# Kernel optimization log

Hardware: AMD Instinct MI355X
Metric: run time of the kernel (lower is better)

The kernel has to match this reference:

```python
import jax, jax.numpy as jnp
from jax import lax
import numpy as np

D_MODEL = 1024
BATCH = 8
SEQ = 2048
DEPTH = 2

SB_HEADS = 8
SB_HEAD_DIM = 64
SB_WIDTH = SB_HEADS * SB_HEAD_DIM
SB_BLOCK = 128
SSD_WIDTH = D_MODEL
SSD_HEAD_DIM = 64
SSD_HEADS = SSD_WIDTH // SSD_HEAD_DIM
SSD_GROUPS = 2
SSD_STATE = 64
SSD_CONV = 4
SSD_CHUNK = 128
SSD_CONV_CH = SSD_WIDTH + 2 * SSD_GROUPS * SSD_STATE
RW_HEAD_DIM = 64
RW_WIDTH = D_MODEL // 2
RW_HEADS = RW_WIDTH // RW_HEAD_DIM
RW_DECAY_RANK = 64
RW_ICLR_RANK = 64
N_BRANCH = 3
SB_COLS = 4 * SB_WIDTH
SSD_COLS = SSD_WIDTH + SSD_CONV_CH + SSD_HEADS
RW_COLS = 4 * RW_WIDTH + RW_DECAY_RANK + RW_ICLR_RANK
GATE_COLS = N_BRANCH * D_MODEL
N_IN = SB_COLS + SSD_COLS + RW_COLS + GATE_COLS
RMS_EPS = 1e-6
GN_EPS = 64e-5


def _split(x, sizes):
    idx = np.cumsum(sizes)[:-1].tolist()
    return jnp.split(x, idx, axis=-1)


def rms_norm(x, g):
    xf = x.astype(jnp.float32)
    y = xf * lax.rsqrt(jnp.mean(xf * xf, axis=-1, keepdims=True) + RMS_EPS)
    return (y * g.astype(jnp.float32)).astype(x.dtype)


def stick_breaking_attention(q, k, v):
    b, s, h, dh = q.shape
    scale = dh ** -0.5
    outs = []
    for i in range(s // SB_BLOCK):
        q0 = i * SB_BLOCK
        end = q0 + SB_BLOCK
        qb, kb, vb = q[:, q0:end], k[:, :end], v[:, :end]
        z = jnp.einsum('bqhd,bkhd->bhqk', qb, kb).astype(jnp.float32) * scale
        t_idx = q0 + jnp.arange(SB_BLOCK)
        s_idx = jnp.arange(end)
        mask = s_idx[None, :] < t_idx[:, None]
        log_beta = jax.nn.log_sigmoid(z)
        log_keep = jnp.where(mask, jax.nn.log_sigmoid(-z), 0.0)
        after = lax.cumsum(log_keep, axis=3, reverse=True) - log_keep
        att = jnp.where(mask, jnp.exp(log_beta + after), 0.0)
        outs.append(jnp.einsum('bhqk,bkhd->bqhd', att.astype(v.dtype), vb))
    return jnp.concatenate(outs, axis=1).reshape(b, s, h * dh)


def causal_depthwise_conv(x, w, bias):
    kw, ch = w.shape
    y = lax.conv_general_dilated(x, w[:, None, :], window_strides=(1,), padding=[(kw - 1, 0)],
                                 dimension_numbers=('NWC', 'WIO', 'NWC'), feature_group_count=ch)
    return y + bias


def segsum(a):
    t = a.shape[-1]
    rep = jnp.broadcast_to(a[..., None], a.shape + (t,))
    strict = jnp.tril(jnp.ones((t, t), dtype=bool), -1)
    cs = jnp.cumsum(jnp.where(strict, rep, 0), axis=-2)
    return jnp.where(jnp.tril(jnp.ones((t, t), dtype=bool)), cs, -jnp.inf)


def ssd_mixer(xbc_raw, dt_raw, conv_w, conv_b, dt_bias, a_log, d_skip):
    b, s, _ = xbc_raw.shape
    c, l, g = s // SSD_CHUNK, SSD_CHUNK, SSD_GROUPS
    j, p, n = SSD_HEADS // SSD_GROUPS, SSD_HEAD_DIM, SSD_STATE
    xbc = jax.nn.silu(causal_depthwise_conv(xbc_raw, conv_w, conv_b))
    xs, bm, cm = _split(xbc, [SSD_WIDTH, g * n, g * n])
    xs = xs.reshape(b, c, l, g, j, p)
    bm = bm.reshape(b, c, l, g, n)
    cm = cm.reshape(b, c, l, g, n)
    dt = jax.nn.softplus(dt_raw + dt_bias).reshape(b, c, l, g, j)
    a_head = -jnp.exp(a_log).reshape(g, j)
    da = jnp.moveaxis(dt * a_head, 2, -1)
    x_dt = xs * dt[..., None]
    a_cs = jnp.cumsum(da, axis=-1)
    decay_in = jnp.exp(segsum(da))
    cb = jnp.einsum('bclgn,bcsgn->bcgls', cm, bm)
    y_diag = jnp.einsum('bcgls,bcgjls,bcsgjp->bclgjp', cb, decay_in, x_dt)
    decay_states = jnp.exp(a_cs[..., -1:] - a_cs)
    states = jnp.einsum('bclgn,bcgjl,bclgjp->bcgjpn', bm, decay_states, x_dt)
    last = jnp.pad(jnp.moveaxis(a_cs[..., -1], 1, -1), [(0, 0), (0, 0), (0, 0), (1, 0)])
    decay_chunk = jnp.exp(segsum(last))
    states_p = jnp.concatenate([jnp.zeros_like(states[:, :1]), states], axis=1)
    new_states = jnp.einsum('bgjzc,bcgjpn->bzgjpn', decay_chunk, states_p)
    prev_states = new_states[:, :-1]
    y_off = jnp.einsum('bclgn,bcgjpn,bcgjl->bclgjp', cm, prev_states, jnp.exp(a_cs))
    y = y_diag + y_off + xs * d_skip.reshape(g, j)[:, :, None]
    return y.reshape(b, s, SSD_WIDTH)


def _rwkv7_step(state, inp):
    r_t, w_t, k_t, v_t, kk_t, a_t = inp
    sa = jnp.einsum('bhij,bhj->bhi', state, -kk_t)
    state = (state * w_t[:, :, None, :] + sa[..., None] * (kk_t * a_t)[:, :, None, :]
             + v_t[..., None] * k_t[:, :, None, :])
    y_t = jnp.einsum('bhij,bhj->bhi', state, r_t)
    return state, y_t


def rwkv7_mixer(slab, mu, w0, w_up, a0, a_up, k_k, k_a, r_k, ln_g, ln_b):
    b, s, _ = slab.shape
    hh, nn = RW_HEADS, RW_HEAD_DIM
    prev = jnp.pad(slab[:, :-1], [(0, 0), (1, 0), (0, 0)])
    mixed = slab + (prev - slab) * mu
    r, k, v, gate, w_lo, a_lo = _split(mixed, [RW_WIDTH] * 4 + [RW_DECAY_RANK, RW_ICLR_RANK])
    w = -jax.nn.softplus(-(w0 + jnp.tanh(w_lo) @ w_up)) - 0.5
    decay = jnp.exp(-jnp.exp(w.astype(jnp.float32)))
    a = jax.nn.sigmoid(a0 + a_lo @ a_up)
    kk = (k * k_k).reshape(b, s, hh, nn).astype(jnp.float32)
    kk = kk / jnp.maximum(jnp.sqrt(jnp.sum(kk * kk, axis=-1, keepdims=True)), 1e-12)
    k = k * (1 + (a - 1) * k_a)
    heads = lambda t: t.reshape(b, s, hh, nn).astype(jnp.float32)
    r4, k4, v4, a4, w4 = heads(r), heads(k), heads(v), heads(a), heads(decay)
    seq_first = lambda t: jnp.moveaxis(t, 1, 0)
    state0 = jnp.zeros((b, hh, nn, nn), jnp.float32)
    _, ys = lax.scan(_rwkv7_step, state0,
                     (seq_first(r4), seq_first(w4), seq_first(k4), seq_first(v4), seq_first(kk), seq_first(a4)))
    y = jnp.moveaxis(ys, 0, 1)
    mean = jnp.mean(y, axis=-1, keepdims=True)
    var = jnp.mean(jnp.square(y - mean), axis=-1, keepdims=True)
    y = ((y - mean) * lax.rsqrt(var + GN_EPS)).reshape(b, s, RW_WIDTH) * ln_g + ln_b
    bonus = jnp.sum(r4 * k4 * r_k, axis=-1, keepdims=True) * v4
    y = y + bonus.reshape(b, s, RW_WIDTH)
    return y.astype(slab.dtype), gate


def hybrid_layer(x, norm_g, w_in, conv_w, conv_b, dt_bias, a_log, d_skip, ssd_norm_g,
                 rw_mu, rw_w0, rw_w_up, rw_a0, rw_a_up, rw_k_k, rw_k_a, rw_r_k, rw_ln_g, rw_ln_b,
                 w_out_sb, w_out_ssd, w_out_rw, w_o):
    b, s, _ = x.shape
    h = rms_norm(x, norm_g)
    proj = h @ w_in
    sb_cols, ssd_cols, rw_cols, gate_cols = _split(proj, [SB_COLS, SSD_COLS, RW_COLS, GATE_COLS])
    q, k, v, sb_gate = _split(sb_cols, [SB_WIDTH] * 4)
    shp = (b, s, SB_HEADS, SB_HEAD_DIM)
    y_sb = stick_breaking_attention(q.reshape(shp), k.reshape(shp), v.reshape(shp)) * jax.nn.silu(sb_gate)
    z, xbc, dt_raw = _split(ssd_cols, [SSD_WIDTH, SSD_CONV_CH, SSD_HEADS])
    y_ssd = ssd_mixer(xbc, dt_raw, conv_w, conv_b, dt_bias, a_log, d_skip)
    y_ssd = rms_norm(y_ssd * jax.nn.silu(z), ssd_norm_g)
    y_rw, rw_gate = rwkv7_mixer(rw_cols, rw_mu, rw_w0, rw_w_up, rw_a0, rw_a_up, rw_k_k, rw_k_a,
                                rw_r_k, rw_ln_g, rw_ln_b)
    y_rw = y_rw * jax.nn.silu(rw_gate)
    g_sb, g_ssd, g_rw = _split(jax.nn.sigmoid(gate_cols), [D_MODEL] * N_BRANCH)
    merged = g_sb * (y_sb @ w_out_sb) + g_ssd * (y_ssd @ w_out_ssd) + g_rw * (y_rw @ w_out_rw)
    return x + merged @ w_o


def setup_inputs(seed: int = 0) -> dict:
    key = jax.random.key(seed)
    ks = jax.random.split(key, 24)
    f32 = jnp.float32
    nrm = lambda k, shp, sc: jax.random.normal(k, shp, f32) * sc
    dt0 = jnp.exp(jax.random.uniform(ks[5], (DEPTH, SSD_HEADS), f32, np.log(1e-3), np.log(1e-1)))
    return {
        "x": nrm(ks[0], (BATCH, SEQ, D_MODEL), 1.0),
        "norm_g": 1.0 + nrm(ks[1], (DEPTH, D_MODEL), 0.02),
        "w_in": nrm(ks[2], (DEPTH, D_MODEL, N_IN), D_MODEL ** -0.5),
        "conv_w": nrm(ks[3], (DEPTH, SSD_CONV, SSD_CONV_CH), SSD_CONV ** -0.5),
        "conv_b": nrm(ks[4], (DEPTH, SSD_CONV_CH), 0.02),
        "dt_bias": dt0 + jnp.log(-jnp.expm1(-dt0)),
        "a_log": jnp.log(jax.random.uniform(ks[6], (DEPTH, SSD_HEADS), f32, 1.0, 16.0)),
        "d_skip": 1.0 + nrm(ks[7], (DEPTH, SSD_HEADS), 0.02),
        "ssd_norm_g": 1.0 + nrm(ks[8], (DEPTH, SSD_WIDTH), 0.02),
        "rw_mu": jax.random.uniform(ks[9], (DEPTH, RW_COLS), f32, 0.0, 1.0),
        "rw_w0": jax.random.uniform(ks[10], (DEPTH, RW_WIDTH), f32, -6.0, -1.0),
        "rw_w_up": nrm(ks[11], (DEPTH, RW_DECAY_RANK, RW_WIDTH), 0.1),
        "rw_a0": nrm(ks[12], (DEPTH, RW_WIDTH), 0.1),
        "rw_a_up": nrm(ks[13], (DEPTH, RW_ICLR_RANK, RW_WIDTH), 0.1),
        "rw_k_k": 0.85 + nrm(ks[14], (DEPTH, RW_WIDTH), 0.02),
        "rw_k_a": 1.0 + nrm(ks[15], (DEPTH, RW_WIDTH), 0.02),
        "rw_r_k": nrm(ks[16], (DEPTH, RW_HEADS, RW_HEAD_DIM), 0.1),
        "rw_ln_g": 1.0 + nrm(ks[17], (DEPTH, RW_WIDTH), 0.02),
        "rw_ln_b": nrm(ks[18], (DEPTH, RW_WIDTH), 0.02),
        "w_out_sb": nrm(ks[19], (DEPTH, SB_WIDTH, D_MODEL), SB_WIDTH ** -0.5),
        "w_out_ssd": nrm(ks[20], (DEPTH, SSD_WIDTH, D_MODEL), SSD_WIDTH ** -0.5),
        "w_out_rw": nrm(ks[21], (DEPTH, RW_WIDTH, D_MODEL), RW_WIDTH ** -0.5),
        "w_o": nrm(ks[22], (DEPTH, D_MODEL, D_MODEL), D_MODEL ** -0.5),
        "final_g": 1.0 + nrm(ks[23], (D_MODEL,), 0.02),
    }


def reference(x, norm_g, w_in, conv_w, conv_b, dt_bias, a_log, d_skip, ssd_norm_g,
              rw_mu, rw_w0, rw_w_up, rw_a0, rw_a_up, rw_k_k, rw_k_a, rw_r_k, rw_ln_g, rw_ln_b,
              w_out_sb, w_out_ssd, w_out_rw, w_o, final_g):
    for i in range(DEPTH):
        x = hybrid_layer(x, norm_g[i], w_in[i], conv_w[i], conv_b[i], dt_bias[i], a_log[i], d_skip[i],
                         ssd_norm_g[i], rw_mu[i], rw_w0[i], rw_w_up[i], rw_a0[i], rw_a_up[i], rw_k_k[i],
                         rw_k_a[i], rw_r_k[i], rw_ln_g[i], rw_ln_b[i], w_out_sb[i], w_out_ssd[i],
                         w_out_rw[i], w_o[i])
    return rms_norm(x, final_g)
```

## Files before the change

### kernel.hip

```cpp
#include <hip/hip_runtime.h>
#include <hip/hip_cooperative_groups.h>
#include <cstdio>
namespace cg = cooperative_groups;

#define LAS __attribute__((address_space(3)))
typedef unsigned short bf16_t;
typedef short bf16x8 __attribute__((ext_vector_type(8)));
typedef float f32x4 __attribute__((ext_vector_type(4)));
typedef unsigned u32x4 __attribute__((ext_vector_type(4)));
typedef unsigned u32x2 __attribute__((ext_vector_type(2)));

constexpr int TOK = 16384, SEQ = 2048, DM = 1024, NIN = 9616;
constexpr int LDP = 7680;
constexpr int C_Q = 0, C_K = 512, C_V = 1024, C_SBG = 1536, C_Z = 2048, C_XBC = 3072, C_RW = 4352, C_DT = 6528, C_H = 6656;
constexpr int C_M = 0, C_G = 3072, C_YRW = 4352;
constexpr int R_GATE = 6656, R_SB = 9728, R_SSD = 10752, R_RWO = 11776, R_WO = 12800, WT_ROWS = 13824;
constexpr size_t OFF_P = 0, SZ_P = (size_t)TOK * LDP * 2;
constexpr size_t OFF_WT = OFF_P + SZ_P, SZ_WT = (size_t)WT_ROWS * 1024 * 2;
constexpr size_t OFF_YRAW = OFF_WT + SZ_WT, SZ_YRAW = (size_t)TOK * 512 * 2;
constexpr size_t OFF_SSQ = OFF_YRAW + SZ_YRAW, SZ_SSQ = (size_t)TOK * 32 * 4;
constexpr size_t OFF_RSTD = OFF_SSQ + SZ_SSQ, SZ_RSTD = (size_t)TOK * 4;
constexpr size_t OFF_BONUS = OFF_RSTD + SZ_RSTD, SZ_BONUS = (size_t)TOK * 8 * 4;
constexpr size_t OFF_BAR = OFF_BONUS + SZ_BONUS, SZ_BAR = 16384;
constexpr size_t OFF_BCC = OFF_BAR + SZ_BAR, SZ_BCC = (size_t)TOK * 256 * 2;
// ... 380 lines not shown
        u32x2 ov; ov.x = cvt_pk_bf16(o[ds][0] * siluf_(bf_lo(gv.x)), o[ds][1] * siluf_(bf_hi(gv.x))); ov.y = cvt_pk_bf16(o[ds][2] * siluf_(bf_lo(gv.y)), o[ds][3] * siluf_(bf_hi(gv.y)));
        *(u32x2*)gp = ov; }
    __syncthreads();
}

__device__ __forceinline__ void bc_prepass(const Params& p, int layer) {
    const bf16_t* P = (const bf16_t*)(p.ws + OFF_P); bf16_t* BCc = (bf16_t*)(p.ws + OFF_BCC);
    const float* cw = p.in[3] + (size_t)layer * 4 * 1280; const float* cb = p.in[4] + layer * 1280;
    const int gt = blockIdx.x * 512 + opaque_tid(), gs = gridDim.x * 512;
    const int c = (gt & 63) * 4, chn = 1024 + c;
    const f32x4 bias = *(const f32x4*)(cb + chn);
    f32x4 w[4];
#pragma unroll
    for (int k = 0; k < 4; ++k) w[k] = *(const f32x4*)(cw + k * 1280 + chn);
    for (int idx0 = gt; idx0 < TOK * 64; idx0 += 4 * gs) {
        u32x2 xv[4][4]; bool ok[4];
#pragma unroll
        for (int u = 0; u < 4; ++u) { const int idx = idx0 + u * gs; ok[u] = idx < TOK * 64; const int tok = ok[u] ? (idx >> 6) : 0; const int t = tok & (SEQ - 1);
            const bf16_t* xp = P + (size_t)tok * LDP + C_XBC + chn;
#pragma unroll
            for (int k = 0; k < 4; ++k) { const int ts = t - 3 + k; const unsigned xm = ts >= 0 ? 0xFFFFFFFFu : 0u;
                u32x2 x = *(const u32x2*)(xp + (ptrdiff_t)(ts >= 0 ? k - 3 : 0) * LDP); x.x &= xm; x.y &= xm; xv[u][k] = x; } }
#pragma unroll
        for (int u = 0; u < 4; ++u) { const int idx = idx0 + u * gs; const int tok = ok[u] ? (idx >> 6) : 0;
            f32x4 a = bias;
#pragma unroll
            for (int k = 0; k < 4; ++k) { a[0] += w[k][0] * bf_lo(xv[u][k].x); a[1] += w[k][1] * bf_hi(xv[u][k].x); a[2] += w[k][2] * bf_lo(xv[u][k].y); a[3] += w[k][3] * bf_hi(xv[u][k].y); }
            u32x2 o; o.x = cvt_pk_bf16(siluf_(a[0]), siluf_(a[1])); o.y = cvt_pk_bf16(siluf_(a[2]), siluf_(a[3]));
            if (ok[u]) *(u32x2*)(BCc + (size_t)tok * 256 + c) = o; }
    }
}

__device__ __forceinline__ void ssd_item(const Params& p, int layer, unsigned char* shm, int item) {
    const int ph = item & 1, hh = (item >> 1) & 15, b = item >> 5, grp = hh >> 3;
    bf16_t* P = (bf16_t*)(p.ws + OFF_P); float* SSQ = (float*)(p.ws + OFF_SSQ);
    const int tid = opaque_tid(), wave = tid >> 6, lane = tid & 63, lq = lane & 15, g = lane >> 4;
    const size_t rowbase = (size_t)b * SEQ;
    const float* cw = p.in[3] + (size_t)layer * 4 * 1280; const float* cb = p.in[4] + layer * 1280;
    const float dtb = p.in[5][layer * 16 + hh], Aneg = -__expf(p.in[6][layer * 16 + hh]), Dsk = p.in[7][layer * 16 + hh];
    float* XS = (float*)shm;
    float* YS = XS + 2048;
    float* DTs = YS + 2048;
    float* ACS = DTs + 64;
    bf16_t* Cb = (bf16_t*)(ACS + 64);
    bf16_t* Bb = Cb + 64 * 72;
    bf16_t* BT = Bb + 64 * 72;
    bf16_t* Mx = BT + 64 * 72;
    bf16_t* XT = Mx + 64 * 72;
    bf16_t* XwT = XT + 32 * 72;
    bf16_t* SbT = XwT + 32 * 72;
    f32x4 Sacc = (f32x4){0.f, 0.f, 0.f, 0.f};
    const bf16_t* BCc = (const bf16_t*)(p.ws + OFF_BCC);
    const int x_tt = tid >> 3, x_c = (tid & 7) * 4, x_chn = hh * 64 + ph * 32 + x_c;
    const int bc_q = tid & 7;
    const f32x4 xbias = *(const f32x4*)(cb + x_chn);
    f32x4 xw[4];
#pragma unroll
    for (int k = 0; k < 4; ++k) xw[k] = *(const f32x4*)(cw + k * 1280 + x_chn);
    u32x2 sx[4]; u32x4 bc0, bc1; bf16_t sdt = 0;
    auto ssd_load = [&](int tb) {
        const int t = tb + x_tt;
        const bf16_t* xp = P + (rowbase + t) * LDP + C_XBC + x_chn;
#pragma unroll
        for (int k = 0; k < 4; ++k) { const int ts = t - 3 + k; const unsigned xm = ts >= 0 ? 0xFFFFFFFFu : 0u;
            u32x2 xv = *(const u32x2*)(xp + (ptrdiff_t)(ts >= 0 ? k - 3 : 0) * LDP); xv.x &= xm; xv.y &= xm; sx[k] = xv; }
        const bf16_t* bp = BCc + (rowbase + t) * 256 + (bc_q < 4 ? grp * 64 + bc_q * 16 : 128 + grp * 64 + (bc_q - 4) * 16);
        bc0 = *(const u32x4*)bp; bc1 = *(const u32x4*)(bp + 8);
        if (tid < 64) sdt = P[(rowbase + tb + tid) * LDP + C_DT + hh];
    };
    ssd_load(0);
    for (int ch = 0; ch < SEQ / 64; ++ch) {
        const int t0 = ch * 64;
        __syncthreads();
        const int o_tt = tid >> 3, o_p4 = (tid & 7) * 4;
        bf16_t* zp = P + (rowbase + t0 + o_tt) * LDP + C_Z + hh * 64 + ph * 32 + o_p4;
        const u32x2 zv = *(const u32x2*)zp;
        { f32x4 a = xbias;
#pragma unroll
            for (int k = 0; k < 4; ++k) { a[0] += xw[k][0] * bf_lo(sx[k].x); a[1] += xw[k][1] * bf_hi(sx[k].x); a[2] += xw[k][2] * bf_lo(sx[k].y); a[3] += xw[k][3] * bf_hi(sx[k].y); }
            a[0] = siluf_(a[0]); a[1] = siluf_(a[1]); a[2] = siluf_(a[2]); a[3] = siluf_(a[3]);
            const unsigned q0 = cvt_pk_bf16(a[0], a[1]), q1 = cvt_pk_bf16(a[2], a[3]); const int tt = x_tt, c = x_c;
            *(f32x4*)(XS + tt * 32 + c) = a;
            XT[(c + 0) * 72 + tt] = (bf16_t)(q0 & 0xFFFF); XT[(c + 1) * 72 + tt] = (bf16_t)(q0 >> 16); XT[(c + 2) * 72 + tt] = (bf16_t)(q1 & 0xFFFF); XT[(c + 3) * 72 + tt] = (bf16_t)(q1 >> 16);
            if (bc_q < 4) { const int n = bc_q * 16; *(u32x4*)(Bb + tt * 72 + n) = bc0; *(u32x4*)(Bb + tt * 72 + n + 8) = bc1;
                const unsigned wv[8] = {bc0.x, bc0.y, bc0.z, bc0.w, bc1.x, bc1.y, bc1.z, bc1.w};
#pragma unroll
                for (int e = 0; e < 8; ++e) { BT[(n + 2 * e) * 72 + tt] = (bf16_t)(wv[e] & 0xFFFF); BT[(n + 2 * e + 1) * 72 + tt] = (bf16_t)(wv[e] >> 16); } }
            else { const int n = (bc_q - 4) * 16; *(u32x4*)(Cb + tt * 72 + n) = bc0; *(u32x4*)(Cb + tt * 72 + n + 8) = bc1; } }
        if (tid < 64) { const float dt = softplusf_(bf2f(sdt) + dtb); DTs[tid] = dt;
            float x = dt * Aneg;
#pragma unroll
            for (int o = 1; o < 64; o <<= 1) { const float v = __shfl_up(x, o); if (lane >= o) x += v; }
            ACS[tid] = x; }
        if (ch + 1 < SEQ / 64) ssd_load(t0 + 64);
        __syncthreads();
        const float acsL = ACS[63];
        { const int pp = tid >> 4, s4 = (tid & 15) * 4; float v[4];
#pragma unroll
            for (int e = 0; e < 4; ++e) { const int sidx = s4 + e; v[e] = XS[sidx * 32 + pp] * DTs[sidx] * __expf(acsL - ACS[sidx]); }
            *(u32x2*)(XwT + pp * 72 + s4) = (u32x2){cvt_pk_bf16(v[0], v[1]), cvt_pk_bf16(v[2], v[3])}; }
        { const int pi = wave >> 2, ni = wave & 3;
#pragma unroll
            for (int r = 0; r < 4; ++r) SbT[(16 * pi + 4 * g + r) * 72 + 16 * ni + lq] = (bf16_t)(cvt_pk_bf16(Sacc[r], 0.f) & 0xFFFF); }
        { const int ti = wave >> 1;
#pragma unroll
            for (int sj = 0; sj < 2; ++sj) { const int si = 2 * (wave & 1) + sj;
                f32x4 acc = (f32x4){0.f, 0.f, 0.f, 0.f};
                if (si <= ti) {
                    const bf16_t* ap = Cb + (16 * ti + lq) * 72 + 8 * g; const bf16_t* bp = Bb + (16 * si + lq) * 72 + 8 * g;
                    acc = __builtin_amdgcn_mfma_f32_16x16x32_bf16(*(const bf16x8*)ap, *(const bf16x8*)bp, acc, 0, 0, 0);
                    acc = __builtin_amdgcn_mfma_f32_16x16x32_bf16(*(const bf16x8*)(ap + 32), *(const bf16x8*)(bp + 32), acc, 0, 0, 0);
                }
                const int sidx = 16 * si + lq; const float as = ACS[sidx], ds = DTs[sidx];
#pragma unroll
                for (int r = 0; r < 4; ++r) { const int t = 16 * ti + 4 * g + r; const float val = (sidx <= t) ? acc[r] * __expf(ACS[t] - as) * ds : 0.f;
                    Mx[t * 72 + sidx] = (bf16_t)(cvt_pk_bf16(val, 0.f) & 0xFFFF); } } }
        __syncthreads();
        { const int ti = wave >> 1, pi = wave & 1;
            const bf16_t* ap = Mx + (16 * ti + lq) * 72 + 8 * g; const bf16_t* bp = XT + (16 * pi + lq) * 72 + 8 * g;
            const bf16_t* cp = Cb + (16 * ti + lq) * 72 + 8 * g; const bf16_t* sp = SbT + (16 * pi + lq) * 72 + 8 * g;
            f32x4 a1 = (f32x4){0.f, 0.f, 0.f, 0.f}, a2 = (f32x4){0.f, 0.f, 0.f, 0.f};
            a1 = __builtin_amdgcn_mfma_f32_16x16x32_bf16(*(const bf16x8*)ap, *(const bf16x8*)bp, a1, 0, 0, 0);
            a1 = __builtin_amdgcn_mfma_f32_16x16x32_bf16(*(const bf16x8*)(ap + 32), *(const bf16x8*)(bp + 32), a1, 0, 0, 0);
            a2 = __builtin_amdgcn_mfma_f32_16x16x32_bf16(*(const bf16x8*)cp, *(const bf16x8*)sp, a2, 0, 0, 0);
            a2 = __builtin_amdgcn_mfma_f32_16x16x32_bf16(*(const bf16x8*)(cp + 32), *(const bf16x8*)(sp + 32), a2, 0, 0, 0);
#pragma unroll
            for (int r = 0; r < 4; ++r) { const int t = 16 * ti + 4 * g + r, pc = 16 * pi + lq;
                YS[t * 32 + pc] = a1[r] + __expf(ACS[t]) * a2[r] + Dsk * XS[t * 32 + pc]; } }
        { const int pi = wave >> 2, ni = wave & 3; const float dl = __expf(acsL);
            Sacc = Sacc * dl;
            const bf16_t* ap = XwT + (16 * pi + lq) * 72 + 8 * g; const bf16_t* bp = BT + (16 * ni + lq) * 72 + 8 * g;
            Sacc = __builtin_amdgcn_mfma_f32_16x16x32_bf16(*(const bf16x8*)ap, *(const bf16x8*)bp, Sacc, 0, 0, 0);
            Sacc = __builtin_amdgcn_mfma_f32_16x16x32_bf16(*(const bf16x8*)(ap + 32), *(const bf16x8*)(bp + 32), Sacc, 0, 0, 0); }
        __syncthreads();
        { const int tt = o_tt, p4 = o_p4; const f32x4 y4 = *(const f32x4*)(YS + tt * 32 + p4);
            const float u0 = y4[0] * siluf_(bf_lo(zv.x)), u1 = y4[1] * siluf_(bf_hi(zv.x)), u2 = y4[2] * siluf_(bf_lo(zv.y)), u3 = y4[3] * siluf_(bf_hi(zv.y));
            u32x2 ov; ov.x = cvt_pk_bf16(u0, u1); ov.y = cvt_pk_bf16(u2, u3); *(u32x2*)zp = ov;
            float q = u0 * u0 + u1 * u1 + u2 * u2 + u3 * u3;
            q += __shfl_xor(q, 1); q += __shfl_xor(q, 2); q += __shfl_xor(q, 4);
            if ((tid & 7) == 0) SSQ[(rowbase + t0 + tt) * 32 + hh * 2 + ph] = q; }
    }
    __syncthreads();
}

__device__ __forceinline__ float fast_tanh(float x) { return 1.f - 2.f * __builtin_amdgcn_rcpf(1.f + __expf(2.f * x)); }
__device__ __forceinline__ void pbar4(LAS volatile unsigned* cnt, unsigned& tgt, int lane) {
    tgt += 4u;
    asm volatile("s_waitcnt lgkmcnt(0)" ::: "memory");
    if (lane == 0) __hip_atomic_fetch_add((LAS unsigned*)cnt, 1u, __ATOMIC_RELAXED, __HIP_MEMORY_SCOPE_WORKGROUP);
    while (*cnt < tgt) __builtin_amdgcn_s_sleep(1);
    asm volatile("" ::: "memory");
}
__device__ __forceinline__ void rwkv_item(const Params& p, int layer, unsigned char* shm, int item) {
    const int qtr = item & 3, h = (item >> 2) & 7, b = item >> 5;
    bf16_t* P = (bf16_t*)(p.ws + OFF_P); bf16_t* YRAW = (bf16_t*)(p.ws + OFF_YRAW); float* BONUS = (float*)(p.ws + OFF_BONUS);
    const int tid = opaque_tid(), wave = tid >> 6, lane = tid & 63, lq = lane & 15, g = lane >> 4;
    const size_t rowbase = (size_t)b * SEQ;
    const float* mu = p.in[9] + layer * 2176;
    const float* w0 = p.in[10] + layer * 512; const float* wup = p.in[11] + (size_t)layer * 64 * 512;
    const float* a0 = p.in[12] + layer * 512; const float* aup = p.in[13] + (size_t)layer * 64 * 512;
    const float* kkp = p.in[14] + layer * 512; const float* kap = p.in[15] + layer * 512; const float* rkp = p.in[16] + layer * 512;
    constexpr int SETF = 6 * 2048;
    float* SET0 = (float*)shm;
    float* AA = SET0 + 2 * SETF;
    float* Yb = AA + 2048;
    bf16_t* WLb = (bf16_t*)(Yb + 1024);
    bf16_t* ALb = WLb + 32 * 72;
    LAS volatile unsigned* pcnt = (LAS volatile unsigned*)((LAS unsigned char*)shm + (2 * SETF + 2048 + 1024) * 4 + 2 * 32 * 72 * 2);
    const int csub = wave & 3;
    bf16x8 bfr[2][2]; float lw0[2];
#pragma unroll
    for (int mat = 0; mat < 2; ++mat) { const float* up = (mat ? aup : wup) + h * 64 + csub * 16 + lq;
#pragma unroll
        for (int ks = 0; ks < 2; ++ks) { unsigned w[4];
#pragma unroll
            for (int e2 = 0; e2 < 4; ++e2) { const int m0 = 32 * ks + 8 * g + 2 * e2; w[e2] = cvt_pk_bf16(up[(size_t)m0 * 512], up[(size_t)(m0 + 1) * 512]); }
            u32x4 wv = (u32x4){w[0], w[1], w[2], w[3]}; bfr[mat][ks] = __builtin_bit_cast(bf16x8, wv); }
        lw0[mat] = (mat ? a0 : w0)[h * 64 + csub * 16 + lq]; }
    const int ej = (tid & 15) * 4;
    const f32x4 c_kk = *(const f32x4*)(kkp + h * 64 + ej), c_ka = *(const f32x4*)(kap + h * 64 + ej), c_rk = *(const f32x4*)(rkp + h * 64 + ej);
    const f32x4 mu_r = *(const f32x4*)(mu + h * 64 + ej), mu_k = *(const f32x4*)(mu + 512 + h * 64 + ej), mu_v = *(const f32x4*)(mu + 1024 + h * 64 + ej);
    const f32x4 mu_w = *(const f32x4*)(mu + 2048 + ej), mu_a = *(const f32x4*)(mu + 2112 + ej);
    float s0 = 0.f, s1 = 0.f, s2 = 0.f, s3 = 0.f;
    const int irow = qtr * 16 + (wave & 3) * 4 + g;
    unsigned ptgt = 0u;
    const int pm = tid - 256, e2t = pm >> 4;
    u32x2 cva[2][5], pva[2][5];
    auto rw_load = [&](int ch) {
#pragma unroll
        for (int ps = 0; ps < 2; ++ps) { const int tl = e2t + 16 * ps, t = ch * 32 + tl; const bf16_t* cur = P + (rowbase + t) * LDP + C_RW; const bool hp = t > 0; const bf16_t* prv = hp ? cur - LDP : cur;
#pragma unroll
            for (int i = 0; i < 5; ++i) { const int col = (i == 0 ? h * 64 : i == 1 ? 512 + h * 64 : i == 2 ? 1024 + h * 64 : i == 3 ? 2048 : 2112) + ej;
                cva[ps][i] = *(const u32x2*)(cur + col); pva[ps][i] = *(const u32x2*)(prv + col); } }
    };
    auto prep = [&](int ch, float* SET) {
        float* Rm = SET; float* Km = SET + 2048; float* Vm = SET + 4096; float* DEC = SET + 6144; float* KK = SET + 8192; float* BB = SET + 10240;
#pragma unroll
        for (int ps = 0; ps < 2; ++ps) { const int tl = e2t + 16 * ps, t = ch * 32 + tl; const unsigned pmask = t > 0 ? 0xFFFFFFFFu : 0u;
#pragma unroll
            for (int i = 0; i < 5; ++i) {
                const u32x2 cv = cva[ps][i]; u32x2 pv = pva[ps][i]; pv.x &= pmask; pv.y &= pmask;
                const f32x4 m4 = i == 0 ? mu_r : i == 1 ? mu_k : i == 2 ? mu_v : i == 3 ? mu_w : mu_a;
                float c[4] = {bf_lo(cv.x), bf_hi(cv.x), bf_lo(cv.y), bf_hi(cv.y)}; const float q[4] = {bf_lo(pv.x), bf_hi(pv.x), bf_lo(pv.y), bf_hi(pv.y)};
#pragma unroll
                for (int e = 0; e < 4; ++e) c[e] = c[e] + (q[e] - c[e]) * m4[e];
                if (i == 0) *(f32x4*)(Rm + tl * 64 + ej) = (f32x4){c[0], c[1], c[2], c[3]};
                else if (i == 1) *(f32x4*)(Km + tl * 64 + ej) = (f32x4){c[0], c[1], c[2], c[3]};
                else if (i == 2) *(f32x4*)(Vm + tl * 64 + ej) = (f32x4){c[0], c[1], c[2], c[3]};
                else if (i == 3) { u32x2 o; o.x = cvt_pk_bf16(fast_tanh(c[0]), fast_tanh(c[1])); o.y = cvt_pk_bf16(fast_tanh(c[2]), fast_tanh(c[3])); *(u32x2*)(WLb + tl * 72 + ej) = o; }
                else { u32x2 o; o.x = cvt_pk_bf16(c[0], c[1]); o.y = cvt_pk_bf16(c[2], c[3]); *(u32x2*)(ALb + tl * 72 + ej) = o; } } }
        if (ch + 1 < SEQ / 32) rw_load(ch + 1);
        pbar4(pcnt, ptgt, lane);
#pragma unroll
        for (int mat = 0; mat < 2; ++mat)
#pragma unroll
            for (int ts = 0; ts < 2; ++ts) { const bf16_t* ap = (mat ? ALb : WLb) + (16 * ts + lq) * 72 + 8 * g;
                const bf16x8 a0f = *(const bf16x8*)ap, a1f = *(const bf16x8*)(ap + 32);
                f32x4 c = (f32x4){0.f, 0.f, 0.f, 0.f};
                c = __builtin_amdgcn_mfma_f32_16x16x32_bf16(a0f, bfr[mat][0], c, 0, 0, 0);
                c = __builtin_amdgcn_mfma_f32_16x16x32_bf16(a1f, bfr[mat][1], c, 0, 0, 0);
#pragma unroll
                for (int r = 0; r < 4; ++r) { const int tt = 16 * ts + 4 * g + r; const float x = lw0[mat] + c[r];
                    if (mat == 0) DEC[tt * 64 + csub * 16 + lq] = __expf(-0.60653066f * sigmoidf_(x));
                    else AA[tt * 64 + csub * 16 + lq] = sigmoidf_(x); } }
        pbar4(pcnt, ptgt, lane);
#pragma unroll
        for (int ps = 0; ps < 2; ++ps) { const int tl = e2t + 16 * ps;
            const f32x4 k4 = *(const f32x4*)(Km + tl * 64 + ej), a4 = *(const f32x4*)(AA + tl * 64 + ej), r4 = *(const f32x4*)(Rm + tl * 64 + ej);
            f32x4 kr, kt; float ss = 0.f, bo = 0.f;
#pragma unroll
            for (int e = 0; e < 4; ++e) { kr[e] = k4[e] * c_kk[e]; ss += kr[e] * kr[e]; kt[e] = k4[e] * (1.f + (a4[e] - 1.f) * c_ka[e]); bo += r4[e] * kt[e] * c_rk[e]; }
            ss = allred16(ss); bo = allred16(bo);
            const float inv = __builtin_amdgcn_rsqf(fmaxf(ss, 1e-24f));
            f32x4 kk4, b4;
#pragma unroll
            for (int e = 0; e < 4; ++e) { kk4[e] = kr[e] * inv; b4[e] = kk4[e] * a4[e]; }
            *(f32x4*)(Km + tl * 64 + ej) = kt; *(f32x4*)(KK + tl * 64 + ej) = kk4; *(f32x4*)(BB + tl * 64 + ej) = b4;
            if (qtr == 0 && (tid & 15) == 0) BONUS[(rowbase + ch * 32 + tl) * 8 + h] = bo; }
    };
    auto yraw_store = [&](int ch) {
#pragma unroll
        for (int ps = 0; ps < 2; ++ps) { const int tl = e2t + 16 * ps, il = tid & 15;
            YRAW[(rowbase + ch * 32 + tl) * 512 + h * 64 + qtr * 16 + il] = (bf16_t)(cvt_pk_bf16(Yb[(ch & 1) * 512 + tl * 16 + il], 0.f) & 0xFFFF); }
    };
    if (tid == 0) *pcnt = 0u;
    __syncthreads();
    if (wave >= 4) { rw_load(0); prep(0, SET0); }
    for (int ch = 0; ch < SEQ / 32; ++ch) {
        __syncthreads();
        if (wave < 4) {
            const float* SET = SET0 + (ch & 1) * SETF;
            const float* Rm = SET; const float* Km = SET + 2048; const float* Vm = SET + 4096; const float* DEC = SET + 6144; const float* KK = SET + 8192; const float* BB = SET + 10240;
            float* Yw = Yb + (ch & 1) * 512;
#define RW_LOAD(W, K, KKv, Bv, Rv, V, tt_) do { W = *(const f32x4*)(DEC + (tt_) * 64 + lq * 4); K = *(const f32x4*)(Km + (tt_) * 64 + lq * 4); KKv = *(const f32x4*)(KK + (tt_) * 64 + lq * 4); \
        Bv = *(const f32x4*)(BB + (tt_) * 64 + lq * 4); Rv = *(const f32x4*)(Rm + (tt_) * 64 + lq * 4); V = Vm[(tt_) * 64 + irow]; } while (0)
#define RW_STEP(W, K, KKv, Bv, Rv, V, tt_) do { float sa = s0 * KKv[0] + s1 * KKv[1] + s2 * KKv[2] + s3 * KKv[3]; \
        const float u0 = s0 * W[0] + V * K[0], u1 = s1 * W[1] + V * K[1], u2 = s2 * W[2] + V * K[2], u3 = s3 * W[3] + V * K[3]; \
        sa = -allred16(sa); s0 = u0 + sa * Bv[0]; s1 = u1 + sa * Bv[1]; s2 = u2 + sa * Bv[2]; s3 = u3 + sa * Bv[3]; \
        float y = s0 * Rv[0] + s1 * Rv[1] + s2 * Rv[2] + s3 * Rv[3]; y = allred16(y); if (lq == 0) Yw[(tt_) * 16 + wave * 4 + g] = y; } while (0)
            f32x4 wA, kA, kkA, bA, rA, wB, kB, kkB, bB, rB; float vA, vB;
            RW_LOAD(wA, kA, kkA, bA, rA, vA, 0);
            for (int tt = 0; tt < 32; tt += 2) {
                RW_LOAD(wB, kB, kkB, bB, rB, vB, tt + 1);
                RW_STEP(wA, kA, kkA, bA, rA, vA, tt);
                const int t2 = (tt + 2 < 32) ? tt + 2 : 31;
                RW_LOAD(wA, kA, kkA, bA, rA, vA, t2);
                RW_STEP(wB, kB, kkB, bB, rB, vB, tt + 1);
            }
#undef RW_LOAD
#undef RW_STEP
        } else {
            if (ch > 0) yraw_store(ch - 1);
            if (ch + 1 < SEQ / 32) prep(ch + 1, SET0 + ((ch + 1) & 1) * SETF);
        }
    }
    __syncthreads();
    if (wave >= 4) yraw_store(SEQ / 32 - 1);
    __syncthreads();
}

__device__ __forceinline__ void rw_post(const Params& p, int layer) {
    bf16_t* P = (bf16_t*)(p.ws + OFF_P); const bf16_t* YRAW = (const bf16_t*)(p.ws + OFF_YRAW);
    const float* BONUS = (const float*)(p.ws + OFF_BONUS); const float* SSQ = (const float*)(p.ws + OFF_SSQ); float* RSTD = (float*)(p.ws + OFF_RSTD);
    const float* mu = p.in[9] + layer * 2176; const float* lng = p.in[17] + layer * 512; const float* lnb = p.in[18] + layer * 512;
    const int gt = blockIdx.x * 512 + opaque_tid(), gs = gridDim.x * 512;
    {
        const int c = (gt & 127) * 4, h = c >> 6;
        const f32x4 muv = *(const f32x4*)(mu + 1024 + c), mug = *(const f32x4*)(mu + 1536 + c);
        const f32x4 lg = *(const f32x4*)(lng + c), lb = *(const f32x4*)(lnb + c);
        for (int idx0 = gt; idx0 < TOK * 128; idx0 += 4 * gs) {
            u32x2 yv[4], vc[4], gc[4], vp[4], gp[4]; float bn[4]; unsigned pm[4]; bool ok[4];
#pragma unroll
            for (int u = 0; u < 4; ++u) { const int idx = idx0 + u * gs; ok[u] = idx < TOK * 128; const int tok = ok[u] ? (idx >> 7) : 0;
                const bf16_t* cur = P + (size_t)tok * LDP + C_RW; const bool hp = (tok & (SEQ - 1)) > 0; const bf16_t* prv = hp ? cur - LDP : cur; pm[u] = hp ? 0xFFFFFFFFu : 0u;
                yv[u] = *(const u32x2*)(YRAW + (size_t)tok * 512 + c);
                vc[u] = *(const u32x2*)(cur + 1024 + c); gc[u] = *(const u32x2*)(cur + 1536 + c);
                vp[u] = *(const u32x2*)(prv + 1024 + c); gp[u] = *(const u32x2*)(prv + 1536 + c);
                bn[u] = BONUS[(size_t)tok * 8 + h]; }
#pragma unroll
            for (int u = 0; u < 4; ++u) { const int idx = idx0 + u * gs; const int tok = ok[u] ? (idx >> 7) : 0;
                float y[4] = {bf_lo(yv[u].x), bf_hi(yv[u].x), bf_lo(yv[u].y), bf_hi(yv[u].y)};
                const float mean = allred16(y[0] + y[1] + y[2] + y[3]) * (1.f / 64.f);
                float d[4], vs = 0.f;
#pragma unroll
                for (int e = 0; e < 4; ++e) { d[e] = y[e] - mean; vs += d[e] * d[e]; }
                const float var = allred16(vs) * (1.f / 64.f);
                const float rs = rsqrtf(var + 64e-5f);
                const unsigned m = pm[u];
                const float vcur[4] = {bf_lo(vc[u].x), bf_hi(vc[u].x), bf_lo(vc[u].y), bf_hi(vc[u].y)}, vprv[4] = {bf_lo(vp[u].x & m), bf_hi(vp[u].x & m), bf_lo(vp[u].y & m), bf_hi(vp[u].y & m)};
                const float gcur[4] = {bf_lo(gc[u].x), bf_hi(gc[u].x), bf_lo(gc[u].y), bf_hi(gc[u].y)}, gprv[4] = {bf_lo(gp[u].x & m), bf_hi(gp[u].x & m), bf_lo(gp[u].y & m), bf_hi(gp[u].y & m)};
                float o[4];
#pragma unroll
                for (int e = 0; e < 4; ++e) { const float vm = vcur[e] + (vprv[e] - vcur[e]) * muv[e], gm = gcur[e] + (gprv[e] - gcur[e]) * mug[e];
                    o[e] = (d[e] * rs * lg[e] + lb[e] + bn[u] * vm) * siluf_(gm); }
                u32x2 ov; ov.x = cvt_pk_bf16(o[0], o[1]); ov.y = cvt_pk_bf16(o[2], o[3]);
                if (ok[u]) *(u32x2*)(P + (size_t)tok * LDP + C_YRW + c) = ov; }
        }
    }
    for (int tok = gt; tok < TOK; tok += gs) { const f32x4* q = (const f32x4*)(SSQ + (size_t)tok * 32); float s = 0.f;
#pragma unroll
        for (int i = 0; i < 8; ++i) { const f32x4 v = q[i]; s += v[0] + v[1] + v[2] + v[3]; }
        RSTD[tok] = rsqrtf(s * (1.f / 1024.f) + 1e-6f); }
}

#define XB_TMO      128
#define XB_XCNT(j)  (256  + 64 * (j))
#define XB_XSUB(j)  (1280 + 64 * (j))
#define XB_XGEN(j)  (2304 + 64 * (j))
#define XB_TOP      3328
#define XB_TOPGEN   3392
#define XCD_BAR_WORDS 3456
#define XB_SPIN_CAP (1u << 18)
__device__ __forceinline__ unsigned xb_ld(unsigned* p)              { return __hip_atomic_load(p, __ATOMIC_RELAXED, __HIP_MEMORY_SCOPE_AGENT); }
__device__ __forceinline__ unsigned xb_add(unsigned* p, unsigned v) { return __hip_atomic_fetch_add(p, v, __ATOMIC_RELAXED, __HIP_MEMORY_SCOPE_AGENT); }
__device__ __forceinline__ unsigned xb_xcc_id() { return (unsigned)__builtin_amdgcn_s_getreg((3 << 11) | 20) & 0xFu; }
#define XB_SPIN(cond, bar) do { unsigned _sp = 0; while (cond) { __builtin_amdgcn_s_sleep(1); \
    if ((++_sp & 255u) == 0u) { if (xb_ld(&(bar)[XB_TMO])) break; if (_sp > XB_SPIN_CAP) { atomicAdd(&(bar)[XB_TMO], 1u); break; } } } } while (0)
struct XcdBarrier { unsigned* bar; unsigned x; volatile LAS unsigned* st; };
__device__ __forceinline__ XcdBarrier xcd_barrier_post(unsigned* bar, volatile LAS unsigned* st) {
    XcdBarrier b; b.bar = bar; b.x = xb_xcc_id(); b.st = st;
    if (threadIdx.x == 0) (void)xb_add(&bar[XB_XCNT(b.x)], 1u);
    return b;
}
__device__ __forceinline__ void xcd_barrier_complete(unsigned* bar, unsigned x, unsigned& nloc, unsigned& nx) {
    const unsigned G = gridDim.x * gridDim.y * gridDim.z;
    unsigned sum, cnt, mine, sp = 0u;
    for (;;) {
        sum = 0u; cnt = 0u; mine = 0u;
#pragma unroll
        for (unsigned j = 0; j < 16; ++j) { const unsigned c = xb_ld(&bar[XB_XCNT(j)]); sum += c; cnt += (c > 0u) ? 1u : 0u; mine = (j == x) ? c : mine; }
        if (sum == G) break;
        __builtin_amdgcn_s_sleep(1);
        if ((++sp & 255u) == 0u) { if (xb_ld(&bar[XB_TMO])) break; if (sp > XB_SPIN_CAP) { atomicAdd(&bar[XB_TMO], 1u); break; } }
    }
    nloc = mine > 0u ? mine : 1u; nx = cnt > 0u ? cnt : 1u;
}
__device__ __forceinline__ void xcd_barrier(const XcdBarrier& b) {
    asm volatile("s_waitcnt vmcnt(0)" ::: "memory");
    __syncthreads();
    if (threadIdx.x == 0) {
        unsigned* bar = b.bar;
        __builtin_amdgcn_s_waitcnt(0);
        unsigned nloc = b.st[0], nx = b.st[1];
        if (nloc == 0u) { xcd_barrier_complete(bar, b.x, nloc, nx); b.st[0] = nloc; b.st[1] = nx; }
        const unsigned old = xb_add(&bar[XB_XSUB(b.x)], 1u);
        const unsigned gen = old / nloc;
        if (old + 1u == (gen + 1u) * nloc) {
            __builtin_amdgcn_fence(__ATOMIC_RELEASE, "agent");
            asm volatile("s_waitcnt vmcnt(0)" ::: "memory");
            const unsigned og = xb_add(&bar[XB_TOP], 1u);
            const unsigned tg = og / nx;
            if (og + 1u == (tg + 1u) * nx) xb_add(&bar[XB_TOPGEN], 1u);
            else XB_SPIN(xb_ld(&bar[XB_TOPGEN]) == tg, bar);
            __builtin_amdgcn_fence(__ATOMIC_ACQUIRE, "agent");
            xb_add(&bar[XB_XGEN(b.x)], 1u);
            asm volatile("s_waitcnt vmcnt(0)" ::: "memory");
        } else {
            XB_SPIN(xb_ld(&bar[XB_XGEN(b.x)]) == gen, bar);
            __builtin_amdgcn_fence(__ATOMIC_ACQUIRE, "agent");
            asm volatile("s_waitcnt vmcnt(0)" ::: "memory");
        }
    }
    __syncthreads();
}

#define GSYNC() xcd_barrier(xb)
__global__ void __launch_bounds__(512, 2) mega(Params p) {
    extern __shared__ __attribute__((aligned(16))) unsigned char shm[];
    cg::grid_group grid = cg::this_grid();
    volatile LAS unsigned* xst = (volatile LAS unsigned*)((LAS unsigned char*)shm + LDS_BYTES - 16);
    if (threadIdx.x == 0) { xst[0] = 0u; xst[1] = 0u; }
    __syncthreads();
    const XcdBarrier xb = xcd_barrier_post((unsigned*)(p.ws + OFF_BAR), xst);
    const char* Pc = (const char*)(p.ws + OFF_P); const char* WTc = (const char*)(p.ws + OFF_WT);
    bf16_t* P = (bf16_t*)(p.ws + OFF_P);
    const int G = gridDim.x, c = blockIdx.x;
    for (int layer = 0; layer < 2; ++layer) {
        phase0(p, layer, shm);
        if (layer == 0) grid.sync(); else GSYNC();
        { SchedInproj S{Pc, WTc, G, c}; EpiInproj E{P}; pg8::gemm_phase<true>((LAS unsigned char*)shm, S, E); }
        GSYNC();
        bc_prepass(p, layer);
        GSYNC();
        for (int it = c; it < 256; it += G) rwkv_item(p, layer, shm, it);
        for (int it = c; it < 256; it += G) ssd_item(p, layer, shm, it);
        for (int it = c; it < 1024; it += G) attn_item(p, shm, it);
        GSYNC();
        rw_post(p, layer);
        GSYNC();
        { SchedC1 S{Pc, WTc, G, c}; EpiC1 E{P, (const float*)(p.ws + OFF_RSTD)}; pg8::gemm_phase<true>((LAS unsigned char*)shm, S, E); }
        GSYNC();
        { SchedOut S{Pc, WTc, G, c}; EpiOut E{layer == 0 ? p.in[0] : p.out, p.out}; pg8::gemm_phase<false>((LAS unsigned char*)shm, S, E); }
        GSYNC();
    }
    { const int tid = opaque_tid(), wave = tid >> 6, lane = tid & 63; const float* fg = p.in[23];
        for (int row = blockIdx.x * 8 + wave; row < TOK; row += gridDim.x * 8) { float* xr = p.out + (size_t)row * DM;
            f32x4 v[4]; float ss = 0.f;
#pragma unroll
            for (int i = 0; i < 4; ++i) { v[i] = *(const f32x4*)(xr + i * 256 + lane * 4); ss += v[i][0] * v[i][0] + v[i][1] * v[i][1] + v[i][2] * v[i][2] + v[i][3] * v[i][3]; }
            ss = wave_sum(ss);
            const float rs = rsqrtf(ss * (1.f / DM) + 1e-6f);
#pragma unroll
            for (int i = 0; i < 4; ++i) { const f32x4 g = *(const f32x4*)(fg + i * 256 + lane * 4); *(f32x4*)(xr + i * 256 + lane * 4) = v[i] * rs * g; } } }
}

extern "C" void kernel_launch(void* const* d_in, const int* in_sizes, int n_in, void* d_out, int out_size, void* d_ws, size_t ws_size, hipStream_t stream) {
    static int grid_blocks = 0;
    if (grid_blocks == 0) {
        if (n_in != 24 || out_size != TOK * DM || ws_size < WS_NEED) { fprintf(stderr, "kernel_launch: unexpected shapes (n_in %d out %d ws %zu need %zu)\n", n_in, out_size, ws_size, (size_t)WS_NEED); grid_blocks = -1; return; }
        int dev = 0, cus = 0, per_cu = 0;
        hipGetDevice(&dev);
        hipDeviceGetAttribute(&cus, hipDeviceAttributeMultiprocessorCount, dev);
        hipFuncSetAttribute((const void*)mega, hipFuncAttributeMaxDynamicSharedMemorySize, LDS_BYTES);
        hipOccupancyMaxActiveBlocksPerMultiprocessor(&per_cu, (const void*)mega, 512, LDS_BYTES);
        if (per_cu < 1) { fprintf(stderr, "kernel_launch: occupancy query says %d blocks per CU\n", per_cu); grid_blocks = -1; return; }
        if (per_cu > 1) per_cu = 1;
        grid_blocks = cus * per_cu;
        grid_blocks &= ~7;
    }
    if (grid_blocks < 0) return;
    Params p{};
    for (int i = 0; i < 24; ++i) p.in[i] = (const float*)d_in[i];
    p.out = (float*)d_out; p.ws = (unsigned char*)d_ws;
    (void)hipMemsetAsync((unsigned char*)d_ws + OFF_BAR, 0, SZ_BAR, stream);
    void* args[] = {&p};
    hipError_t e = hipLaunchCooperativeKernel((const void*)mega, dim3(grid_blocks), dim3(512), args, LDS_BYTES, stream);
    if (e != hipSuccess) fprintf(stderr, "cooperative launch failed: %s (grid %d)\n", hipGetErrorString(e), grid_blocks);
}
```

Before: 2.164 ms.

## Halve RWKV work items with two state rows per lane and split grid across branches

Each RWKV work item now covers half of a head's 64 value rows instead of a quarter, so each lane carries two state rows (sA, sB). The per-step loads of decay, key, kk, b and r are reused across both rows, and there are half as many items doing the shared prep. The grid is also split: the first half of the blocks runs the 128 RWKV items while the second half runs the SSD and attention items concurrently, so the long sequential RWKV scan overlaps the other branches instead of running before them. The risks are longer per-item RWKV latency, higher register pressure, and load imbalance between the two halves of the grid.

```diff
diff --git a/kernel.hip b/kernel.hip
--- a/kernel.hip
+++ b/kernel.hip
@@ -556,7 +556,7 @@
     asm volatile("" ::: "memory");
 }
 __device__ __forceinline__ void rwkv_item(const Params& p, int layer, unsigned char* shm, int item) {
-    const int qtr = item & 3, h = (item >> 2) & 7, b = item >> 5;
+    const int half = item & 1, h = (item >> 1) & 7, b = item >> 4;
     bf16_t* P = (bf16_t*)(p.ws + OFF_P); bf16_t* YRAW = (bf16_t*)(p.ws + OFF_YRAW); float* BONUS = (float*)(p.ws + OFF_BONUS);
     const int tid = opaque_tid(), wave = tid >> 6, lane = tid & 63, lq = lane & 15, g = lane >> 4;
     const size_t rowbase = (size_t)b * SEQ;
@@ -568,9 +568,9 @@
     float* SET0 = (float*)shm;
     float* AA = SET0 + 2 * SETF;
     float* Yb = AA + 2048;
-    bf16_t* WLb = (bf16_t*)(Yb + 1024);
+    bf16_t* WLb = (bf16_t*)(Yb + 2048);
     bf16_t* ALb = WLb + 32 * 72;
-    LAS volatile unsigned* pcnt = (LAS volatile unsigned*)((LAS unsigned char*)shm + (2 * SETF + 2048 + 1024) * 4 + 2 * 32 * 72 * 2);
+    LAS volatile unsigned* pcnt = (LAS volatile unsigned*)((LAS unsigned char*)shm + (2 * SETF + 2048 + 2048) * 4 + 2 * 32 * 72 * 2);
     const int csub = wave & 3;
     bf16x8 bfr[2][2]; float lw0[2];
 #pragma unroll
@@ -585,8 +585,8 @@
     const f32x4 c_kk = *(const f32x4*)(kkp + h * 64 + ej), c_ka = *(const f32x4*)(kap + h * 64 + ej), c_rk = *(const f32x4*)(rkp + h * 64 + ej);
     const f32x4 mu_r = *(const f32x4*)(mu + h * 64 + ej), mu_k = *(const f32x4*)(mu + 512 + h * 64 + ej), mu_v = *(const f32x4*)(mu + 1024 + h * 64 + ej);
     const f32x4 mu_w = *(const f32x4*)(mu + 2048 + ej), mu_a = *(const f32x4*)(mu + 2112 + ej);
-    float s0 = 0.f, s1 = 0.f, s2 = 0.f, s3 = 0.f;
-    const int irow = qtr * 16 + (wave & 3) * 4 + g;
+    f32x4 sA = (f32x4){0.f, 0.f, 0.f, 0.f}, sB = (f32x4){0.f, 0.f, 0.f, 0.f};
+    const int irow = half * 32 + (wave & 3) * 8 + g * 2;
     unsigned ptgt = 0u;
     const int pm = tid - 256, e2t = pm >> 4;
     u32x2 cva[2][5], pva[2][5];
@@ -640,12 +640,14 @@
 #pragma unroll
             for (int e = 0; e < 4; ++e) { kk4[e] = kr[e] * inv; b4[e] = kk4[e] * a4[e]; }
             *(f32x4*)(Km + tl * 64 + ej) = kt; *(f32x4*)(KK + tl * 64 + ej) = kk4; *(f32x4*)(BB + tl * 64 + ej) = b4;
-            if (qtr == 0 && (tid & 15) == 0) BONUS[(rowbase + ch * 32 + tl) * 8 + h] = bo; }
+            if (half == 0 && (tid & 15) == 0) BONUS[(rowbase + ch * 32 + tl) * 8 + h] = bo; }
     };
     auto yraw_store = [&](int ch) {
 #pragma unroll
-        for (int ps = 0; ps < 2; ++ps) { const int tl = e2t + 16 * ps, il = tid & 15;
-            YRAW[(rowbase + ch * 32 + tl) * 512 + h * 64 + qtr * 16 + il] = (bf16_t)(cvt_pk_bf16(Yb[(ch & 1) * 512 + tl * 16 + il], 0.f) & 0xFFFF); }
+        for (int ps = 0; ps < 2; ++ps)
+#pragma unroll
+            for (int q = 0; q < 2; ++q) { const int tl = e2t + 16 * ps, il = (tid & 15) + 16 * q;
+                YRAW[(rowbase + ch * 32 + tl) * 512 + h * 64 + half * 32 + il] = (bf16_t)(cvt_pk_bf16(Yb[(ch & 1) * 1024 + tl * 32 + il], 0.f) & 0xFFFF); }
     };
     if (tid == 0) *pcnt = 0u;
     __syncthreads();
@@ -655,24 +657,27 @@
         if (wave < 4) {
             const float* SET = SET0 + (ch & 1) * SETF;
             const float* Rm = SET; const float* Km = SET + 2048; const float* Vm = SET + 4096; const float* DEC = SET + 6144; const float* KK = SET + 8192; const float* BB = SET + 10240;
-            float* Yw = Yb + (ch & 1) * 512;
-#define RW_LOAD(W, K, KKv, Bv, Rv, V, tt_) do { W = *(const f32x4*)(DEC + (tt_) * 64 + lq * 4); K = *(const f32x4*)(Km + (tt_) * 64 + lq * 4); KKv = *(const f32x4*)(KK + (tt_) * 64 + lq * 4); \
-        Bv = *(const f32x4*)(BB + (tt_) * 64 + lq * 4); Rv = *(const f32x4*)(Rm + (tt_) * 64 + lq * 4); V = Vm[(tt_) * 64 + irow]; } while (0)
-#define RW_STEP(W, K, KKv, Bv, Rv, V, tt_) do { float sa = s0 * KKv[0] + s1 * KKv[1] + s2 * KKv[2] + s3 * KKv[3]; \
-        const float u0 = s0 * W[0] + V * K[0], u1 = s1 * W[1] + V * K[1], u2 = s2 * W[2] + V * K[2], u3 = s3 * W[3] + V * K[3]; \
-        sa = -allred16(sa); s0 = u0 + sa * Bv[0]; s1 = u1 + sa * Bv[1]; s2 = u2 + sa * Bv[2]; s3 = u3 + sa * Bv[3]; \
-        float y = s0 * Rv[0] + s1 * Rv[1] + s2 * Rv[2] + s3 * Rv[3]; y = allred16(y); if (lq == 0) Yw[(tt_) * 16 + wave * 4 + g] = y; } while (0)
-            f32x4 wA, kA, kkA, bA, rA, wB, kB, kkB, bB, rB; float vA, vB;
-            RW_LOAD(wA, kA, kkA, bA, rA, vA, 0);
+            float* Yw = Yb + (ch & 1) * 1024;
+            struct Ops { f32x4 w, k, q, b, r; float v0, v1; };
+            auto ld = [&](Ops& o, int tt) { const int off = tt * 64 + lq * 4;
+                o.w = *(const f32x4*)(DEC + off); o.k = *(const f32x4*)(Km + off); o.q = *(const f32x4*)(KK + off); o.b = *(const f32x4*)(BB + off); o.r = *(const f32x4*)(Rm + off);
+                const float* vp = Vm + tt * 64 + irow; o.v0 = vp[0]; o.v1 = vp[1]; };
+            auto step = [&](const Ops& o, int tt) {
+                const f32x4 da = sA * o.q, db = sB * o.q; float sa0 = (da[0] + da[1]) + (da[2] + da[3]), sa1 = (db[0] + db[1]) + (db[2] + db[3]);
+                const f32x4 uA = sA * o.w + o.k * o.v0, uB = sB * o.w + o.k * o.v1;
+                sa0 = -allred16(sa0); sa1 = -allred16(sa1);
+                sA = uA + o.b * sa0; sB = uB + o.b * sa1;
+                const f32x4 ea = sA * o.r, eb = sB * o.r; float y0 = (ea[0] + ea[1]) + (ea[2] + ea[3]), y1 = (eb[0] + eb[1]) + (eb[2] + eb[3]);
+                y0 = allred16(y0); y1 = allred16(y1);
+                if (lq == 0) { float* yp = Yw + tt * 32 + (wave & 3) * 8 + g * 2; yp[0] = y0; yp[1] = y1; } };
+            Ops oa, ob;
+            ld(oa, 0);
             for (int tt = 0; tt < 32; tt += 2) {
-                RW_LOAD(wB, kB, kkB, bB, rB, vB, tt + 1);
-                RW_STEP(wA, kA, kkA, bA, rA, vA, tt);
-                const int t2 = (tt + 2 < 32) ? tt + 2 : 31;
-                RW_LOAD(wA, kA, kkA, bA, rA, vA, t2);
-                RW_STEP(wB, kB, kkB, bB, rB, vB, tt + 1);
+                ld(ob, tt + 1);
+                step(oa, tt);
+                ld(oa, (tt + 2 < 32) ? tt + 2 : 31);
+                step(ob, tt + 1);
             }
-#undef RW_LOAD
-#undef RW_STEP
         } else {
             if (ch > 0) yraw_store(ch - 1);
             if (ch + 1 < SEQ / 32) prep(ch + 1, SET0 + ((ch + 1) & 1) * SETF);
@@ -806,9 +811,11 @@
         GSYNC();
         bc_prepass(p, layer);
         GSYNC();
-        for (int it = c; it < 256; it += G) rwkv_item(p, layer, shm, it);
-        for (int it = c; it < 256; it += G) ssd_item(p, layer, shm, it);
-        for (int it = c; it < 1024; it += G) attn_item(p, shm, it);
+        { const int Gh = G >> 1;
+            if (c < Gh) { for (int it = c; it < 128; it += Gh) rwkv_item(p, layer, shm, it); }
+            else { const int c2 = c - Gh;
+                for (int it = c2; it < 256; it += Gh) ssd_item(p, layer, shm, it);
+                for (int it = c2; it < 1024; it += Gh) attn_item(p, shm, it); } }
         GSYNC();
         rw_post(p, layer);
         GSYNC();
```

After: 2.041 ms. 5.7% less time.
